# Performance work log

Measured on AMD Instinct MI355X. Metric: run time of the kernel, lower is better.

## Reference

```python
import math
import jax, jax.numpy as jnp
from jax import lax
import numpy as np

D_MODEL = 1024
BATCH = 4
SEQ = 8192
DEPTH = 2

CONV_WIDTH = D_MODEL // 4
CONV_KSIZE = 31
ML_HEADS = 4
ML_HEAD_DIM = D_MODEL // 16
ML_WIDTH = ML_HEADS * ML_HEAD_DIM
ML_QK_CONV = 4
ML_CHUNK = 128
DA_HEADS = 4
DA_QK_DIM = D_MODEL // 16
DA_V_DIM = 2 * DA_QK_DIM
DA_WIDTH = DA_HEADS * DA_V_DIM
Q_BLOCK = 128
D_FF = 4 * D_MODEL
SPLIT_SIZES = (CONV_WIDTH, CONV_WIDTH,
               2 * ML_WIDTH, ML_WIDTH, ML_WIDTH,
               ML_HEADS, ML_HEADS,
               DA_HEADS * 2 * DA_QK_DIM, DA_HEADS * 2 * DA_QK_DIM, DA_WIDTH)
SPLIT_POINTS = tuple(int(p) for p in np.cumsum(SPLIT_SIZES)[:-1])
D_IN_PROJ = sum(SPLIT_SIZES)
DEEPNORM_ALPHA = (2 * DEPTH) ** 0.25
DEEPNORM_BETA = (8 * DEPTH) ** -0.25
LN_EPS = 1e-5


def layer_norm(x, g, b=None):
    xf = x.astype(jnp.float32)
    mu = jnp.mean(xf, axis=-1, keepdims=True)
    var = jnp.mean(jnp.square(xf - mu), axis=-1, keepdims=True)
    y = ((xf - mu) * lax.rsqrt(var + LN_EPS)).astype(x.dtype) * g
    return y if b is None else y + b


def rms_norm(x, g):
    xf = x.astype(jnp.float32)
    y = xf * lax.rsqrt(jnp.mean(jnp.square(xf), axis=-1, keepdims=True) + LN_EPS)
    return y.astype(x.dtype) * g


def causal_depthwise_conv(x, w, b):
    ksize, ch = w.shape
    y = lax.conv_general_dilated(x, w[:, None, :].astype(x.dtype), window_strides=(1,),
                                 padding=((ksize - 1, 0),),
                                 dimension_numbers=('NWC', 'WIO', 'NWC'),
                                 feature_group_count=ch)
    return y + b


def mlstm_chunkwise(q, k, v, log_i, log_f):
    bsz, nh, s, dh = q.shape
    nc = s // ML_CHUNK
    f32 = jnp.float32
    q = q.astype(f32).reshape(bsz, nh, nc, ML_CHUNK, dh)
    k = (k.astype(f32) * dh ** -0.5).reshape(bsz, nh, nc, ML_CHUNK, dh)
    v = v.astype(f32).reshape(bsz, nh, nc, ML_CHUNK, dh)
    log_i = log_i.astype(f32).reshape(bsz, nh, nc, ML_CHUNK)
    log_f = log_f.astype(f32).reshape(bsz, nh, nc, ML_CHUNK)
    b = jnp.cumsum(log_f, axis=-1)
    g = b[..., -1]
    w_end = g[..., None] - b + log_i
    m_loc = jnp.max(w_end, axis=-1)
    p_end = jnp.exp(w_end - m_loc[..., None])
    c_loc = jnp.einsum('bhcsv,bhcsk->bhcvk', p_end[..., None] * v, k)
    n_loc = jnp.einsum('bhcs,bhcsk->bhck', p_end, k)

    def step(carry, xs):
        c, n, m = carry
        g_c, m_c, c_c, n_c = xs
        m_new = jnp.maximum(g_c + m, m_c)
        a = jnp.exp(g_c + m - m_new)
        e = jnp.exp(m_c - m_new)
        c_new = a[..., None, None] * c + e[..., None, None] * c_c
        n_new = a[..., None] * n + e[..., None] * n_c
        return (c_new, n_new, m_new), (c, n, m)

    init = (jnp.zeros((bsz, nh, dh, dh), f32), jnp.zeros((bsz, nh, dh), f32),
            jnp.zeros((bsz, nh), f32))
    xs = (jnp.moveaxis(g, 2, 0), jnp.moveaxis(m_loc, 2, 0),
          jnp.moveaxis(c_loc, 2, 0), jnp.moveaxis(n_loc, 2, 0))
    _, (c_prev, n_prev, m_prev) = lax.scan(step, init, xs)
    c_prev = jnp.moveaxis(c_prev, 0, 2)
    n_prev = jnp.moveaxis(n_prev, 0, 2)
    m_prev = jnp.moveaxis(m_prev, 0, 2)

    causal = jnp.tril(jnp.ones((ML_CHUNK, ML_CHUNK), dtype=bool))
    d = jnp.where(causal, b[..., :, None] - b[..., None, :] + log_i[..., None, :], -jnp.inf)
    inter = b + m_prev[..., None]
    m_pos = jnp.maximum(inter, jnp.max(d, axis=-1))
    a_inter = jnp.exp(inter - m_pos)
    sc = jnp.einsum('bhcjd,bhcsd->bhcjs', q, k) * jnp.exp(d - m_pos[..., None])
    num = (a_inter[..., None] * jnp.einsum('bhcvk,bhcjk->bhcjv', c_prev, q)
           + jnp.einsum('bhcjs,bhcsv->bhcjv', sc, v))
    den = a_inter * jnp.einsum('bhck,bhcjk->bhcj', n_prev, q) + jnp.sum(sc, axis=-1)
    h = num / jnp.maximum(jnp.abs(den), jnp.exp(-m_pos))[..., None]
    return h.reshape(bsz, nh, s, dh)


def diff_attention(q, k, v, lam, norm_g):
    bsz, s, nh, _, dk = q.shape
    dv = v.shape[-1]
    nqb = s // Q_BLOCK
    scale = dk ** -0.5
    kh = k.transpose(0, 2, 3, 1, 4)
    vh = v.transpose(0, 2, 1, 3)
    qb = q.transpose(0, 2, 3, 1, 4).reshape(bsz, nh, 2, nqb, Q_BLOCK, dk).transpose(3, 0, 1, 2, 4, 5)
    kpos = jnp.arange(s)

    def block(args):
        q_blk, i = args
        sc = jnp.einsum('bhmqd,bhmkd->bhmqk', q_blk, kh).astype(jnp.float32) * scale
        qpos = i * Q_BLOCK + jnp.arange(Q_BLOCK)
        sc = jnp.where(kpos[None, :] <= qpos[:, None], sc, -jnp.inf)
        p = jax.nn.softmax(sc, axis=-1)
        w = p[:, :, 0] - lam * p[:, :, 1]
        return jnp.einsum('bhqk,bhkv->bhqv', w.astype(vh.dtype), vh)

    o = lax.map(block, (qb, jnp.arange(nqb)))
    o = o.transpose(1, 0, 3, 2, 4).reshape(bsz, s, nh, dv)
    return rms_norm(o, norm_g)


def hybrid_mixer(x, w_in, b_igate, b_fgate, conv_dw_w, conv_dw_b, conv_ln_g, conv_ln_b,
                 conv_pw_w, conv_pw_b, ml_conv_w, ml_conv_b, ml_norm_g,
                 lam_q1, lam_k1, lam_q2, lam_k2, da_norm_g, w_out, lambda_init):
    bsz, s, _ = x.shape
    u = x @ w_in
    (c_a, c_g, m_qk, m_v, m_o, m_i, m_f, d_q, d_k, d_v) = jnp.split(u, SPLIT_POINTS, axis=-1)

    y = c_a * jax.nn.sigmoid(c_g)
    y = causal_depthwise_conv(y, conv_dw_w, conv_dw_b)
    y = jax.nn.silu(layer_norm(y, conv_ln_g, conv_ln_b))
    y_conv = y @ conv_pw_w + conv_pw_b

    qk = jax.nn.silu(causal_depthwise_conv(m_qk, ml_conv_w, ml_conv_b))
    q_m, k_m = jnp.split(qk, 2, axis=-1)
    to_heads = lambda t: t.reshape(bsz, s, ML_HEADS, ML_HEAD_DIM).transpose(0, 2, 1, 3)
    log_i = (m_i + b_igate).astype(jnp.float32).transpose(0, 2, 1)
    log_f = jax.nn.log_sigmoid((m_f + b_fgate).astype(jnp.float32)).transpose(0, 2, 1)
    h = mlstm_chunkwise(to_heads(q_m), to_heads(k_m), to_heads(m_v), log_i, log_f)
    h = h.transpose(0, 2, 1, 3).astype(x.dtype) * jax.nn.sigmoid(m_o).reshape(bsz, s, ML_HEADS, ML_HEAD_DIM)
    y_ml = layer_norm(h, ml_norm_g.reshape(ML_HEADS, ML_HEAD_DIM)).reshape(bsz, s, ML_WIDTH)

    lam = (jnp.exp(jnp.sum(lam_q1.astype(jnp.float32) * lam_k1.astype(jnp.float32)))
           - jnp.exp(jnp.sum(lam_q2.astype(jnp.float32) * lam_k2.astype(jnp.float32)))
           + lambda_init)
    y_da = diff_attention(d_q.reshape(bsz, s, DA_HEADS, 2, DA_QK_DIM),
                          d_k.reshape(bsz, s, DA_HEADS, 2, DA_QK_DIM),
                          d_v.reshape(bsz, s, DA_HEADS, DA_V_DIM), lam, da_norm_g)
    y_da = (y_da * (1.0 - lambda_init)).reshape(bsz, s, DA_WIDTH)

    return jnp.concatenate([y_conv, y_ml, y_da], axis=-1) @ w_out


def setup_inputs(seed: int = 0) -> dict:
    key = jax.random.key(seed)
    ks = jax.random.split(key, 26)
    L = DEPTH
    nrm = lambda k, shape, scale: jax.random.normal(k, shape, jnp.float32) * scale
    x = nrm(ks[0], (BATCH, SEQ, D_MODEL), 1.0)
    w_in = nrm(ks[1], (L, D_MODEL, D_IN_PROJ), D_MODEL ** -0.5)
    b_igate = nrm(ks[2], (L, ML_HEADS), 0.1)
    b_fgate = (jnp.broadcast_to(jnp.linspace(3.0, 6.0, ML_HEADS, dtype=jnp.float32), (L, ML_HEADS))
               + nrm(ks[3], (L, ML_HEADS), 0.01))
    conv_dw_w = nrm(ks[4], (L, CONV_KSIZE, CONV_WIDTH), CONV_KSIZE ** -0.5)
    conv_dw_b = nrm(ks[5], (L, CONV_WIDTH), 0.01)
    conv_ln_g = 1.0 + nrm(ks[6], (L, CONV_WIDTH), 0.01)
    conv_ln_b = nrm(ks[7], (L, CONV_WIDTH), 0.01)
    conv_pw_w = nrm(ks[8], (L, CONV_WIDTH, CONV_WIDTH), CONV_WIDTH ** -0.5 * DEEPNORM_BETA)
    conv_pw_b = nrm(ks[9], (L, CONV_WIDTH), 0.01)
    ml_conv_w = nrm(ks[10], (L, ML_QK_CONV, 2 * ML_WIDTH), ML_QK_CONV ** -0.5)
    ml_conv_b = nrm(ks[11], (L, 2 * ML_WIDTH), 0.01)
    ml_norm_g = 1.0 + nrm(ks[12], (L, ML_WIDTH), 0.01)
    lam_q1 = nrm(ks[13], (L, DA_QK_DIM), 0.1)
    lam_k1 = nrm(ks[14], (L, DA_QK_DIM), 0.1)
    lam_q2 = nrm(ks[15], (L, DA_QK_DIM), 0.1)
    lam_k2 = nrm(ks[16], (L, DA_QK_DIM), 0.1)
    da_norm_g = 1.0 + nrm(ks[17], (L, DA_V_DIM), 0.01)
    w_out = nrm(ks[18], (L, D_MODEL, D_MODEL), D_MODEL ** -0.5 * DEEPNORM_BETA)
    ln1_g = 1.0 + nrm(ks[19], (L, D_MODEL), 0.01)
    ln1_b = nrm(ks[20], (L, D_MODEL), 0.01)
    w_up = nrm(ks[21], (L, D_MODEL, D_FF), D_MODEL ** -0.5 * DEEPNORM_BETA)
    w_down = nrm(ks[22], (L, D_FF, D_MODEL), D_FF ** -0.5 * DEEPNORM_BETA)
    ln2_g = 1.0 + nrm(ks[23], (L, D_MODEL), 0.01)
    ln2_b = nrm(ks[24], (L, D_MODEL), 0.01)
    return {'x': x, 'w_in': w_in, 'b_igate': b_igate, 'b_fgate': b_fgate,
            'conv_dw_w': conv_dw_w, 'conv_dw_b': conv_dw_b, 'conv_ln_g': conv_ln_g,
            'conv_ln_b': conv_ln_b, 'conv_pw_w': conv_pw_w, 'conv_pw_b': conv_pw_b,
            'ml_conv_w': ml_conv_w, 'ml_conv_b': ml_conv_b, 'ml_norm_g': ml_norm_g,
            'lam_q1': lam_q1, 'lam_k1': lam_k1, 'lam_q2': lam_q2, 'lam_k2': lam_k2,
            'da_norm_g': da_norm_g, 'w_out': w_out, 'ln1_g': ln1_g, 'ln1_b': ln1_b,
            'w_up': w_up, 'w_down': w_down, 'ln2_g': ln2_g, 'ln2_b': ln2_b}


def reference(x, w_in, b_igate, b_fgate, conv_dw_w, conv_dw_b, conv_ln_g, conv_ln_b,
              conv_pw_w, conv_pw_b, ml_conv_w, ml_conv_b, ml_norm_g,
              lam_q1, lam_k1, lam_q2, lam_k2, da_norm_g, w_out, ln1_g, ln1_b,
              w_up, w_down, ln2_g, ln2_b):
    for l in range(DEPTH):
        lambda_init = 0.8 - 0.6 * math.exp(-0.3 * l)
        h = hybrid_mixer(x, w_in[l], b_igate[l], b_fgate[l], conv_dw_w[l], conv_dw_b[l],
                         conv_ln_g[l], conv_ln_b[l], conv_pw_w[l], conv_pw_b[l],
                         ml_conv_w[l], ml_conv_b[l], ml_norm_g[l],
                         lam_q1[l], lam_k1[l], lam_q2[l], lam_k2[l], da_norm_g[l],
                         w_out[l], lambda_init)
        x = layer_norm(DEEPNORM_ALPHA * x + h, ln1_g[l], ln1_b[l])
        h = jnp.square(jax.nn.relu(x @ w_up[l])) @ w_down[l]
        x = layer_norm(DEEPNORM_ALPHA * x + h, ln2_g[l], ln2_b[l])
    return x
```

## Files before the change

### kernel.hip

```cpp
#include <hip/hip_runtime.h>
#include <hip/hip_cooperative_groups.h>
#include <cstdio>
#include <cstdint>
#include <cmath>
namespace cg = cooperative_groups;
namespace pg8 {
#define PG8_LAS __attribute__((address_space(3)))
typedef unsigned short bf16_t;
typedef short bf16x8 __attribute__((ext_vector_type(8)));
typedef float f32x4 __attribute__((ext_vector_type(4)));
typedef unsigned u32x4 __attribute__((ext_vector_type(4)));
constexpr int BM = 256, BK = 64, HALF = 128, HTB = HALF * BK * 2  , STAGE_BYTES = 8 * HTB, NXCD = 8, WGM = 8;

__host__ __device__ __forceinline__ int lds_byte(int r, int c) { const int st = (r >> 4) * 2 + (c >> 5), rr = r & 15, cc = c & 31, ob = rr * 64 + cc * 2; return st * 1024 + (ob ^ (((ob >> 9) & 1) << 5)); }
__host__ __device__ __forceinline__ void stage_rc(int b, int& R, int& C) { const int st = b / 1024, sb = b % 1024, swz = sb ^ (((sb >> 9) & 1) << 5); R = (st >> 1) * 16 + swz / 64; C = (st & 1) * 32 + (swz % 64) / 2; }
__host__ __device__ __forceinline__ int perm32(int rho) { const int n = rho >> 4, i = rho & 15; return 8 * (i >> 2) + 4 * n + (i & 3); }

struct Unit { int pm, pn; };
struct Gemm { const bf16_t* A; const bf16_t* Bt; int M, N, K; };

struct StaticOrder {
    int nM, nN, nwg, G, c;
    __host__ __device__ void init(int M, int N, int G_, int c_) { nM = M / BM; nN = N / BM; nwg = nM * nN; G = G_; c = c_; }
    __host__ __device__ bool next(int i, Unit& u) const {
// ... 169 lines not shown
typedef float f32x4 __attribute__((ext_vector_type(4)));
typedef float f32x16 __attribute__((ext_vector_type(16)));
typedef unsigned u32x4 __attribute__((ext_vector_type(4)));
typedef unsigned u32x2 __attribute__((ext_vector_type(2)));

constexpr int BATCH = 4, SEQ = 8192, DM = 1024, M = BATCH * SEQ, NU = 3072, DFF = 4096, NIN = 3080;
constexpr float LN_EPS = 1e-5f;
constexpr float ALPHA = 1.4142135623730951f;
constexpr int NTHREADS = 512, NWAVES = 8;
constexpr int LDS_BYTES = 147456;

constexpr size_t MiB = 1u << 20;
constexpr size_t WS_CTL = 0, CTL_BYTES = 65536;
constexpr size_t WS_WIN = 2 * MiB, WS_WOUT = 14 * MiB, WS_WUP = 18 * MiB, WS_WDN = 34 * MiB, WS_PW = 50 * MiB, WS_WG = 50 * MiB + 512 * 1024;
constexpr size_t WS_G = 51 * MiB, WS_XB = 52 * MiB, WS_CAT = 116 * MiB, WS_U = 180 * MiB, WS_END = 436 * MiB;
constexpr size_t WS_CL = 372 * MiB, WS_CP = 392 * MiB, WS_MS = 402 * MiB;

constexpr int UC_CA = 0, UC_CG = 256, UC_MQK = 512, UC_MV = 1024, UC_MO = 1280, UC_DQ = 1536, UC_DK = 2048, UC_DV = 2560;

struct Args { const float* in[25]; float* out; unsigned char* ws; };

__device__ __forceinline__ float wave_sum(float v) {
#pragma unroll
    for (int o = 1; o < 64; o <<= 1) v += __shfl_xor(v, o);
    return v;
}
__device__ __forceinline__ unsigned pk_bf16(float lo, float hi) { typedef float f2 __attribute__((ext_vector_type(2))); typedef __bf16 b2 __attribute__((ext_vector_type(2))); f2 v = {lo, hi}; b2 b = __builtin_convertvector(v, b2); return __builtin_bit_cast(unsigned, b); }
__device__ __forceinline__ float bf_lo(unsigned u) { return __uint_as_float(u << 16); }
__device__ __forceinline__ float bf_hi(unsigned u) { return __uint_as_float(u & 0xffff0000u); }
__device__ __forceinline__ float bf2f(bf16_t h) { return __uint_as_float(((unsigned)h) << 16); }
__device__ __forceinline__ bf16_t f2bf(float f) { return (bf16_t)(pk_bf16(f, 0.f) & 0xffffu); }
__device__ __forceinline__ float sigmoidf_(float x) { return 1.f / (1.f + __expf(-x)); }
#define LDS_WAIT() asm volatile("s_waitcnt lgkmcnt(0)" ::: "memory")
__device__ __forceinline__ f32x4 mfma16(bf16x8 a, bf16x8 b, f32x4 c) { return __builtin_amdgcn_mfma_f32_16x16x32_bf16(a, b, c, 0, 0, 0); }
__device__ __forceinline__ f32x16 mfma32(bf16x8 a, bf16x8 b, f32x16 c) { return __builtin_amdgcn_mfma_f32_32x32x16_bf16(a, b, c, 0, 0, 0); }
__device__ __forceinline__ int crow(int r, int hi) { return (r & 3) + 8 * (r >> 2) + 4 * hi; }

__device__ __forceinline__ void transpose_item(const float* W, int ldw, int k0, int nsrc0, bf16_t* WT, int ldt, int ndst0, LAS float* scr, int lane) {
#pragma unroll 8
    for (int i = 0; i < 32; ++i) { const int kk = 2 * i + (lane >> 5); scr[kk * 33 + (lane & 31)] = W[(size_t)(k0 + kk) * ldw + nsrc0 + (lane & 31)]; }
    LDS_WAIT();
    const int c = lane & 7;
#pragma unroll
    for (int j = 0; j < 4; ++j) { const int n = (lane >> 3) + 8 * j; const LAS float* s = scr + (8 * c) * 33 + n;
        u32x4 o; o.x = pk_bf16(s[0 * 33], s[1 * 33]); o.y = pk_bf16(s[2 * 33], s[3 * 33]); o.z = pk_bf16(s[4 * 33], s[5 * 33]); o.w = pk_bf16(s[6 * 33], s[7 * 33]);
        *(u32x4*)(WT + (size_t)(ndst0 + n) * ldt + k0 + 8 * c) = o; }
    LDS_WAIT();
}

template <bool DO_LN, bool DO_GATES>
__device__ __forceinline__ void row_pass(const float* src, float* dstf, bf16_t* dstb, const float* g, const float* bt, const float* Wg, float* G, int gw, int ngw, int lane) {
    for (int m = gw; m < M; m += ngw) {
        const f32x4* xr = (const f32x4*)(src + (size_t)m * DM) + lane;
        f32x4 v[4];
#pragma unroll
        for (int j = 0; j < 4; ++j) v[j] = xr[64 * j];
        if (DO_LN) {
            float s = 0.f;
#pragma unroll
            for (int j = 0; j < 4; ++j) s += (v[j].x + v[j].y) + (v[j].z + v[j].w);
            const float mean = wave_sum(s) * (1.f / DM); float s2 = 0.f;
#pragma unroll
            for (int j = 0; j < 4; ++j) { v[j] = v[j] - mean; s2 += (v[j].x * v[j].x + v[j].y * v[j].y) + (v[j].z * v[j].z + v[j].w * v[j].w); }
            const float rstd = 1.f / sqrtf(wave_sum(s2) * (1.f / DM) + LN_EPS);
            f32x4* of = (f32x4*)(dstf + (size_t)m * DM) + lane;
#pragma unroll
            for (int j = 0; j < 4; ++j) { const f32x4 gg = ((const f32x4*)g)[lane + 64 * j], bb = ((const f32x4*)bt)[lane + 64 * j]; v[j] = v[j] * rstd * gg + bb; of[64 * j] = v[j]; }
        }
        u32x2* ob = (u32x2*)(dstb + (size_t)m * DM) + lane;
#pragma unroll
        for (int j = 0; j < 4; ++j) { u32x2 w; w.x = pk_bf16(v[j].x, v[j].y); w.y = pk_bf16(v[j].z, v[j].w); ob[64 * j] = w; }
        if (DO_GATES) {
            float keep = 0.f;
#pragma unroll
            for (int jg = 0; jg < 8; ++jg) { float s = 0.f;
#pragma unroll
                for (int j = 0; j < 4; ++j) { const f32x4 w = ((const f32x4*)(Wg + jg * DM))[lane + 64 * j]; s += (v[j].x * w.x + v[j].y * w.y) + (v[j].z * w.z + v[j].w * w.w); }
                s = wave_sum(s); if (lane == jg) keep = s; }
            if (lane < 8) G[(size_t)m * 8 + lane] = keep;
        }
    }
}

constexpr int AT_KB = 64 * 272, AT_VB = 64 * 256, AT_BUF = AT_KB + AT_VB;
__device__ __forceinline__ void attn_unit(LAS unsigned char* lds, const bf16_t* U, bf16_t* CAT, int b, int h, int qb, float lam, float out_scale, const float* gnorm, int tid) {
    asm volatile("" : "+v"(tid));
    const int lane = tid & 63, wid = __builtin_amdgcn_readfirstlane(tid >> 6), r32 = lane & 31, hi = lane >> 5;
    const int mp = wid >> 2, wq = wid & 3;
    const size_t rowbase = (size_t)b * SEQ;
    const int q0 = qb * 128 + wq * 32, qpos = q0 + r32;
    bf16x8 qf[4];
    { const bf16_t* qptr = U + (rowbase + qpos) * NU + UC_DQ + h * 128 + mp * 64 + hi * 8;
#pragma unroll
      for (int d0 = 0; d0 < 4; ++d0) qf[d0] = *(const bf16x8*)(qptr + 16 * d0); }
    const int nt = 2 * qb + 2;
    const bf16_t* kg = U + rowbase * NU + UC_DK + h * 128;
    const bf16_t* vg = U + rowbase * NU + UC_DV + h * 128;
    u32x4 kr[2], vr[2];
#define A_GLOAD(t) do { _Pragma("unroll") for (int i_ = 0; i_ < 2; ++i_) { const int c_ = tid + 512 * i_, row_ = c_ >> 4, ch_ = c_ & 15; \
        kr[i_] = *(const u32x4*)(kg + (size_t)(64 * (t) + row_) * NU + ch_ * 8); vr[i_] = *(const u32x4*)(vg + (size_t)(64 * (t) + row_) * NU + ch_ * 8); } } while (0)
#define A_LSTORE(bs) do { _Pragma("unroll") for (int i_ = 0; i_ < 2; ++i_) { const int c_ = tid + 512 * i_, row_ = c_ >> 4, ch_ = c_ & 15; \
        *(LAS u32x4*)(lds + (bs) * AT_BUF + row_ * 272 + ch_ * 16) = kr[i_]; \
        *(LAS u32x4*)(lds + (bs) * AT_BUF + AT_KB + ((row_ >> 3) * 4 + (ch_ >> 2)) * 512 + (row_ & 7) * 64 + (ch_ & 3) * 16) = vr[i_]; } } while (0)
    f32x16 o[4];
#pragma unroll
    for (int k = 0; k < 4; ++k)
#pragma unroll
        for (int r = 0; r < 16; ++r) o[k][r] = 0.f;
    float m_run = -INFINITY, l_run = 0.f;
    const float C = 0.125f * 1.4426950408889634f;
    const int vboff = (4 * hi + ((lane & 15) >> 2)) * 64 + ((lane >> 4) & 1) * 32 + (lane & 3) * 8;
    A_GLOAD(0); A_LSTORE(0); __syncthreads();
    for (int t = 0; t < nt; ++t) {
        if (t + 1 < nt) A_GLOAD(t + 1);
        if (64 * t <= q0 + 31) {
            const LAS unsigned char* Kb = lds + (t & 1) * AT_BUF; const LAS unsigned char* Vb = Kb + AT_KB;
            f32x16 s0, s1;
#pragma unroll
            for (int r = 0; r < 16; ++r) { s0[r] = 0.f; s1[r] = 0.f; }
#pragma unroll
            for (int d0 = 0; d0 < 4; ++d0) {
                const bf16x8 k0f = *(const LAS bf16x8*)(Kb + r32 * 272 + (mp * 64 + 16 * d0 + 8 * hi) * 2);
                const bf16x8 k1f = *(const LAS bf16x8*)(Kb + (r32 + 32) * 272 + (mp * 64 + 16 * d0 + 8 * hi) * 2);
                s0 = mfma32(k0f, qf[d0], s0); s1 = mfma32(k1f, qf[d0], s1);
            }
#pragma unroll
            for (int r = 0; r < 16; ++r) { s0[r] *= C; s1[r] *= C; }
            if (64 * t + 63 > q0) {
#pragma unroll
                for (int r = 0; r < 16; ++r) { const int key = 64 * t + crow(r, hi); if (key > qpos) s0[r] = -INFINITY; if (key + 32 > qpos) s1[r] = -INFINITY; }
            }
            float mx = fmaxf(s0[0], s1[0]);
#pragma unroll
            for (int r = 1; r < 16; ++r) mx = fmaxf(mx, fmaxf(s0[r], s1[r]));
            mx = fmaxf(mx, __shfl_xor(mx, 32));
            if (__any(mx > m_run + 8.f)) {
                const float mn = fmaxf(m_run, mx); const float f = exp2f(m_run - mn); m_run = mn; l_run *= f;
#pragma unroll
                for (int k = 0; k < 4; ++k)
#pragma unroll
                    for (int r = 0; r < 16; ++r) o[k][r] *= f;
            }
            float ls = 0.f;
#pragma unroll
            for (int r = 0; r < 16; ++r) { s0[r] = exp2f(s0[r] - m_run); s1[r] = exp2f(s1[r] - m_run); ls += s0[r] + s1[r]; }
            l_run += ls;
            bf16x8 pf[4];
            { u32x4 w;
              w.x = pk_bf16(s0[0], s0[1]); w.y = pk_bf16(s0[2], s0[3]); w.z = pk_bf16(s0[4], s0[5]); w.w = pk_bf16(s0[6], s0[7]); pf[0] = __builtin_bit_cast(bf16x8, w);
              w.x = pk_bf16(s0[8], s0[9]); w.y = pk_bf16(s0[10], s0[11]); w.z = pk_bf16(s0[12], s0[13]); w.w = pk_bf16(s0[14], s0[15]); pf[1] = __builtin_bit_cast(bf16x8, w);
              w.x = pk_bf16(s1[0], s1[1]); w.y = pk_bf16(s1[2], s1[3]); w.z = pk_bf16(s1[4], s1[5]); w.w = pk_bf16(s1[6], s1[7]); pf[2] = __builtin_bit_cast(bf16x8, w);
              w.x = pk_bf16(s1[8], s1[9]); w.y = pk_bf16(s1[10], s1[11]); w.z = pk_bf16(s1[12], s1[13]); w.w = pk_bf16(s1[14], s1[15]); pf[3] = __builtin_bit_cast(bf16x8, w); }
            const LAS unsigned char* vb = Vb + vboff;
#pragma unroll
            for (int blk = 0; blk < 4; ++blk)
#pragma unroll
                for (int ks = 0; ks < 4; ++ks) {
                    const s16x4 lo = __builtin_bit_cast(s16x4, __builtin_amdgcn_ds_read_tr16_b64_v4i16((LAS s16x4*)(vb + ks * 4096 + blk * 512)));
                    const s16x4 hh = __builtin_bit_cast(s16x4, __builtin_amdgcn_ds_read_tr16_b64_v4i16((LAS s16x4*)(vb + ks * 4096 + blk * 512 + 2048)));
                    const bf16x8 vf = {lo[0], lo[1], lo[2], lo[3], hh[0], hh[1], hh[2], hh[3]};
                    o[blk] = mfma32(vf, pf[ks], o[blk]);
                }
        }
        if (t + 1 < nt) A_LSTORE((t + 1) & 1);
        __syncthreads();
    }
#undef A_GLOAD
#undef A_LSTORE
    l_run += __shfl_xor(l_run, 32);
    const float inv = 1.f / l_run;
    LAS float* X = (LAS float*)lds + wq * 4096 + lane;
    if (mp == 1) {
        const float sc = inv * lam;
#pragma unroll
        for (int k = 0; k < 4; ++k)
#pragma unroll
            for (int r = 0; r < 16; ++r) X[(k * 16 + r) * 64] = o[k][r] * sc;
    }
    __syncthreads();
    if (mp == 0) {
        float ss = 0.f;
#pragma unroll
        for (int k = 0; k < 4; ++k)
#pragma unroll
            for (int r = 0; r < 16; ++r) { const float v = o[k][r] * inv - X[(k * 16 + r) * 64]; o[k][r] = v; ss += v * v; }
        ss += __shfl_xor(ss, 32);
        const float rn = out_scale / sqrtf(ss * (1.f / 128.f) + LN_EPS);
        bf16_t* orow = CAT + (rowbase + qpos) * DM + 512 + h * 128;
#pragma unroll
        for (int k = 0; k < 4; ++k)
#pragma unroll
            for (int r4 = 0; r4 < 4; ++r4) { const int dv = 32 * k + 8 * r4 + 4 * hi; const f32x4 g4 = *(const f32x4*)(gnorm + dv);
                u32x2 w; w.x = pk_bf16(o[k][4 * r4 + 0] * rn * g4.x, o[k][4 * r4 + 1] * rn * g4.y); w.y = pk_bf16(o[k][4 * r4 + 2] * rn * g4.z, o[k][4 * r4 + 3] * rn * g4.w);
                *(u32x2*)(orow + dv) = w; }
    }
    __syncthreads();
}

__device__ __forceinline__ void conv_unit(LAS unsigned char* lds, const bf16_t* U, bf16_t* CAT, int ct, const float* dw_w, const float* dw_b, const float* ln_g, const float* ln_b,
                                          const bf16_t* PwT, const float* pw_b, int tid) {
    asm volatile("" : "+v"(tid));
    const int lane = tid & 63, wid = __builtin_amdgcn_readfirstlane(tid >> 6);
    const int t0 = ct * 64, pos0 = t0 & (SEQ - 1);
    LAS float* Y = (LAS float*)lds;
    for (int id = tid; id < 94 * 32; id += NTHREADS) {
        const int r = id >> 5, c8 = id & 31; const int pos = pos0 - 30 + r;
        f32x4 y0 = {0.f, 0.f, 0.f, 0.f}, y1 = {0.f, 0.f, 0.f, 0.f};
        if (pos >= 0) {
            const bf16_t* up = U + (size_t)(t0 - 30 + r) * NU + 8 * c8;
            const u32x4 a = *(const u32x4*)(up + UC_CA), g = *(const u32x4*)(up + UC_CG);
            y0.x = bf_lo(a.x) * sigmoidf_(bf_lo(g.x)); y0.y = bf_hi(a.x) * sigmoidf_(bf_hi(g.x)); y0.z = bf_lo(a.y) * sigmoidf_(bf_lo(g.y)); y0.w = bf_hi(a.y) * sigmoidf_(bf_hi(g.y));
            y1.x = bf_lo(a.z) * sigmoidf_(bf_lo(g.z)); y1.y = bf_hi(a.z) * sigmoidf_(bf_hi(g.z)); y1.z = bf_lo(a.w) * sigmoidf_(bf_lo(g.w)); y1.w = bf_hi(a.w) * sigmoidf_(bf_hi(g.w));
        }
        *(LAS f32x4*)(Y + r * 256 + 8 * c8) = y0; *(LAS f32x4*)(Y + r * 256 + 8 * c8 + 4) = y1;
    }
    __syncthreads();
    f32x4 acc[8];
    { const f32x4 bias = *(const f32x4*)(dw_b + 4 * lane);
#pragma unroll
      for (int j = 0; j < 8; ++j) acc[j] = bias; }
#pragma unroll 1
    for (int tp = 0; tp < 31; ++tp) {
        const f32x4 w = *(const f32x4*)(dw_w + tp * 256 + 4 * lane);
        const LAS f32x4* yp = (const LAS f32x4*)(Y + (8 * wid + tp) * 256 + 4 * lane);
#pragma unroll
        for (int j = 0; j < 8; ++j) acc[j] += w * yp[j * 64];
    }
    { const f32x4 gg = *(const f32x4*)(ln_g + 4 * lane), bb = *(const f32x4*)(ln_b + 4 * lane);
#pragma unroll
      for (int j = 0; j < 8; ++j) {
        const float mean = wave_sum((acc[j].x + acc[j].y) + (acc[j].z + acc[j].w)) * (1.f / 256.f);
        f32x4 d = acc[j] - mean;
        const float var = wave_sum((d.x * d.x + d.y * d.y) + (d.z * d.z + d.w * d.w)) * (1.f / 256.f);
        const float rstd = 1.f / sqrtf(var + LN_EPS);
        d = d * rstd * gg + bb;
        d.x = d.x * sigmoidf_(d.x); d.y = d.y * sigmoidf_(d.y); d.z = d.z * sigmoidf_(d.z); d.w = d.w * sigmoidf_(d.w);
        acc[j] = d; } }
    __syncthreads();
    LAS unsigned char* At = lds;
#pragma unroll
    for (int j = 0; j < 8; ++j) { u32x2 w; w.x = pk_bf16(acc[j].x, acc[j].y); w.y = pk_bf16(acc[j].z, acc[j].w); *(LAS u32x2*)(At + (8 * wid + j) * 528 + lane * 8) = w; }
    __syncthreads();
    const int fr = lane & 15, fq = lane >> 4;
    f32x4 c[4][2];
#pragma unroll
    for (int mb = 0; mb < 4; ++mb)
#pragma unroll
        for (int nb = 0; nb < 2; ++nb) c[mb][nb] = (f32x4){0.f, 0.f, 0.f, 0.f};
#pragma unroll
    for (int ks = 0; ks < 8; ++ks) {
        bf16x8 bf[2], af[4];
// ... 215 lines not shown
            { const f32x4 b0 = *(const f32x4*)(cb + c0), b1 = *(const f32x4*)(cb + c0 + 4); y[0] = b0.x; y[1] = b0.y; y[2] = b0.z; y[3] = b0.w; y[4] = b1.x; y[5] = b1.y; y[6] = b1.z; y[7] = b1.w; }
#pragma unroll
            for (int tp = 0; tp < 4; ++tp) {
                const u32x4 x = *(const LAS u32x4*)(lds + S3_P + (j + tp) * 272 + c * 16);
                const f32x4 w0 = *(const f32x4*)(cw + tp * 512 + c0), w1 = *(const f32x4*)(cw + tp * 512 + c0 + 4);
                y[0] += w0.x * bf_lo(x.x); y[1] += w0.y * bf_hi(x.x); y[2] += w0.z * bf_lo(x.y); y[3] += w0.w * bf_hi(x.y);
                y[4] += w1.x * bf_lo(x.z); y[5] += w1.y * bf_hi(x.z); y[6] += w1.z * bf_lo(x.w); y[7] += w1.w * bf_hi(x.w);
            }
            const float sc = (c < 8) ? 1.f : 0.125f;
#pragma unroll
            for (int e = 0; e < 8; ++e) y[e] = y[e] * sigmoidf_(y[e]) * sc;
            u32x4 w; w.x = pk_bf16(y[0], y[1]); w.y = pk_bf16(y[2], y[3]); w.z = pk_bf16(y[4], y[5]); w.w = pk_bf16(y[6], y[7]);
            *(LAS u32x4*)(lds + ((c < 8) ? S3_Q : S3_K) + j * 144 + (c & 7) * 16) = w;
        }
    }
    __syncthreads();
    {   ML_LAUNDER();
        const int j = 16 * wid + fr;
        bf16x8 qfr[2];
#pragma unroll
        for (int ks = 0; ks < 2; ++ks) qfr[ks] = *(const LAS bf16x8*)(lds + S3_Q + j * 144 + (32 * ks + 8 * fq) * 2);
        const float rowt = sROW[j]; float rs = 0.f;
#pragma unroll
        for (int sb = 0; sb < 8; ++sb) {
            f32x4 sacc = {0.f, 0.f, 0.f, 0.f};
#pragma unroll
            for (int ks = 0; ks < 2; ++ks) { const bf16x8 kf = *(const LAS bf16x8*)(lds + S3_K + (16 * sb + fr) * 144 + (32 * ks + 8 * fq) * 2); sacc = mfma16(kf, qfr[ks], sacc); }
            const int s0 = 16 * sb + 4 * fq; float p[4];
#pragma unroll
            for (int e = 0; e < 4; ++e) { const int s = s0 + e; const float v = sacc[e] * __expf(rowt + sCOL[s]); p[e] = (s <= j) ? v : 0.f; rs += p[e]; }
            u32x2 w; w.x = pk_bf16(p[0], p[1]); w.y = pk_bf16(p[2], p[3]);
            *(LAS u32x2*)(lds + S3_P + j * 272 + s0 * 2) = w;
        }
        rs += __shfl_xor(rs, 16); rs += __shfl_xor(rs, 32);
        if (fq == 0) sRS[j] = rs;
    }
    LDS_WAIT();
    {   ML_LAUNDER();
        f32x4 acc[5];
#pragma unroll
        for (int vb = 0; vb < 5; ++vb) acc[vb] = (f32x4){0.f, 0.f, 0.f, 0.f};
#pragma unroll
        for (int ks = 0; ks < 2; ++ks) {
            const bf16x8 qa = *(const LAS bf16x8*)(lds + S3_Q + (16 * wid + fr) * 144 + (32 * ks + 8 * fq) * 2);
#pragma unroll
            for (int vb = 0; vb < 5; ++vb) { const bf16x8 cf = *(const LAS bf16x8*)(lds + S3_CB + (16 * vb + fr) * 144 + (32 * ks + 8 * fq) * 2); acc[vb] = mfma16(qa, cf, acc[vb]); }
        }
        const int jb = 16 * wid + 4 * fq;
        float ai[4], den[4];
#pragma unroll
        for (int e = 0; e < 4; ++e) ai[e] = sAI[jb + e];
#pragma unroll
        for (int vb = 0; vb < 5; ++vb)
#pragma unroll
            for (int e = 0; e < 4; ++e) acc[vb][e] *= ai[e];
#pragma unroll
        for (int e = 0; e < 4; ++e) { const float nq = __shfl(acc[4][e], lane & 48); den[e] = nq + sRS[jb + e]; den[e] = fmaxf(fabsf(den[e]), sEN[jb + e]); }
#pragma unroll
        for (int ks = 0; ks < 4; ++ks) {
            const bf16x8 pa = *(const LAS bf16x8*)(lds + S3_P + (16 * wid + fr) * 272 + (32 * ks + 8 * fq) * 2);
#pragma unroll
            for (int vb = 0; vb < 4; ++vb) { const bf16x8 vf = *(const LAS bf16x8*)(lds + S3_VT + (16 * vb + fr) * 272 + (32 * ks + 8 * fq) * 2); acc[vb] = mfma16(pa, vf, acc[vb]); }
        }
#pragma unroll
        for (int e = 0; e < 4; ++e) {
            const size_t row = row0 + jb + e;
            float hv[4]; float s = 0.f;
#pragma unroll
            for (int vb = 0; vb < 4; ++vb) { const float og = sigmoidf_(bf2f(U[row * NU + UC_MO + 64 * h + 16 * vb + fr])); hv[vb] = acc[vb][e] / den[e] * og; s += hv[vb]; }
            s += __shfl_xor(s, 1); s += __shfl_xor(s, 2); s += __shfl_xor(s, 4); s += __shfl_xor(s, 8);
            const float mean = s * (1.f / 64.f); float q = 0.f;
#pragma unroll
            for (int vb = 0; vb < 4; ++vb) { hv[vb] -= mean; q += hv[vb] * hv[vb]; }
            q += __shfl_xor(q, 1); q += __shfl_xor(q, 2); q += __shfl_xor(q, 4); q += __shfl_xor(q, 8);
            const float rstd = 1.f / sqrtf(q * (1.f / 64.f) + LN_EPS);
#pragma unroll
            for (int vb = 0; vb < 4; ++vb) CAT[row * DM + 256 + 64 * h + 16 * vb + fr] = f2bf(hv[vb] * rstd * ng[64 * h + 16 * vb + fr]);
        }
    }
    __syncthreads();
}

template <int l> __device__ __forceinline__ void run_layer(const Args& args, LAS unsigned char* lds, cg::grid_group& grid) {
    const int tid = threadIdx.x, lane = tid & 63, wid = __builtin_amdgcn_readfirstlane(tid >> 6);
    const int G = gridDim.x, bx = blockIdx.x;
    const int gw = bx * NWAVES + wid, ngw = G * NWAVES;
    unsigned char* ws = args.ws;
    unsigned* ctl = (unsigned*)(ws + WS_CTL);
    bf16_t* WinT = (bf16_t*)(ws + WS_WIN); bf16_t* WoT = (bf16_t*)(ws + WS_WOUT); bf16_t* WupT = (bf16_t*)(ws + WS_WUP); bf16_t* WdT = (bf16_t*)(ws + WS_WDN);
    bf16_t* PwT = (bf16_t*)(ws + WS_PW); float* Wg = (float*)(ws + WS_WG); float* Gt = (float*)(ws + WS_G);
    bf16_t* XB = (bf16_t*)(ws + WS_XB); bf16_t* CAT = (bf16_t*)(ws + WS_CAT); bf16_t* Ub = (bf16_t*)(ws + WS_U); bf16_t* HID = (bf16_t*)(ws + WS_U);
    float* out = args.out;
    const float* x_in = args.in[0];
        {
            pg8::Gemm g{XB, WinT + (size_t)l * NU * DM, M, NU, DM}; pg8::StaticOrder S; S.init(M, NU, G, bx);
            pg8::EpiBf16<0> E{Ub, NU};
            pg8::gemm_phase<pg8::EpiBf16<0>, pg8::StaticOrder, true, true>(lds, g, S, E);
        }
        grid.sync();
        {
            const float lam = ((const float*)ctl)[128 + l];
            const float linit = 0.8f - 0.6f * expf(-0.3f * (float)l);
            LAS int* sitem = (LAS int*)(lds + 140 * 1024);
            constexpr int N_S1 = 1024, N_SC = 16, N_AT = 1024, N_S3 = 1024, N_CV = 512;
            constexpr int E_S1 = N_S1, E_SC = E_S1 + N_SC, E_AT = E_SC + N_AT, E_S3 = E_AT + N_S3, E_CV = E_S3 + N_CV;
            float* CLb = (float*)(ws + WS_CL); bf16_t* CPb = (bf16_t*)(ws + WS_CP); float* MSb = (float*)(ws + WS_MS);
            unsigned* cnt1 = ctl + 1024 + l * 1024; unsigned* flag2 = ctl + 4096 + l * 1024;
#define FETCH_ITEM() do { if (tid == 0) sitem[0] = (int)atomicAdd(ctl + 64 * l, 1u); __syncthreads(); item = sitem[0]; __syncthreads(); } while (0)
            int item; FETCH_ITEM();
            while (item < E_S1) {
                const int bh = item & 15, ch = item >> 4;
                ml_stage1(lds, Ub, Gt, CLb, MSb, cnt1 + 64 * bh, bh, ch, args.in[2] + l * 4, args.in[3] + l * 4, args.in[10] + l * 2048, args.in[11] + l * 512, tid);
                FETCH_ITEM();
            }
            while (item < E_SC) {
                const int bh = item - E_S1;
                ml_scan(CLb, CPb, MSb, cnt1 + 64 * bh, flag2 + 64 * bh, bh, tid);
                FETCH_ITEM();
            }
            while (item < E_AT) {
                const int idx = item - E_SC; const int qb = 63 - (idx >> 4), bh = idx & 15;
                attn_unit(lds, Ub, CAT, bh >> 2, bh & 3, qb, lam, 1.f - linit, args.in[17] + l * 128, tid);
                FETCH_ITEM();
            }
            while (item < E_S3) {
                const int idx = item - E_AT; const int bh = idx & 15, ch = idx >> 4;
                ml_stage3(lds, Ub, Gt, CPb, MSb, flag2 + 64 * bh, CAT, bh, ch, args.in[2] + l * 4, args.in[3] + l * 4, args.in[10] + l * 2048, args.in[11] + l * 512, args.in[12] + l * 256, tid);
                FETCH_ITEM();
            }
            while (item < E_CV) {
                conv_unit(lds, Ub, CAT, item - E_S3, args.in[4] + l * 31 * 256, args.in[5] + l * 256, args.in[6] + l * 256, args.in[7] + l * 256, PwT + (size_t)l * 65536, args.in[9] + l * 256, tid);
                FETCH_ITEM();
            }
#undef FETCH_ITEM
        }
        grid.sync();
        {
            pg8::Gemm g{CAT, WoT + (size_t)l * DM * DM, M, DM, DM}; pg8::StaticOrder S; S.init(M, DM, G, bx);
            pg8::EpiRes E{(l == 0) ? x_in : (const float*)out, out, DM, ALPHA};
            pg8::gemm_phase<pg8::EpiRes, pg8::StaticOrder, true, true>(lds, g, S, E);
        }
        grid.sync();
        row_pass<true, false>(out, out, XB, args.in[19] + l * DM, args.in[20] + l * DM, nullptr, nullptr, gw, ngw, lane);
        grid.sync();
        {
            pg8::Gemm g{XB, WupT + (size_t)l * DFF * DM, M, DFF, DM}; pg8::StaticOrder S; S.init(M, DFF, G, bx);
            pg8::EpiBf16<2> E{HID, DFF};
            pg8::gemm_phase<pg8::EpiBf16<2>, pg8::StaticOrder, true, true>(lds, g, S, E);
        }
        grid.sync();
        {
            pg8::Gemm g{HID, WdT + (size_t)l * DM * DFF, M, DM, DFF}; pg8::StaticOrder S; S.init(M, DM, G, bx);
            pg8::EpiRes E{(const float*)out, out, DM, ALPHA};
            pg8::gemm_phase<pg8::EpiRes, pg8::StaticOrder, true, true>(lds, g, S, E);
        }
        grid.sync();
        if (l == 0) row_pass<true, true>(out, out, XB, args.in[23] + l * DM, args.in[24] + l * DM, Wg + 8 * DM, Gt, gw, ngw, lane);
        else row_pass<true, false>(out, out, XB, args.in[23] + l * DM, args.in[24] + l * DM, nullptr, nullptr, gw, ngw, lane);
        if (l == 0) grid.sync();
}

__global__ void __launch_bounds__(NTHREADS) hymba_fwd(Args args) {
    extern __shared__ __attribute__((aligned(16))) unsigned char lds_raw[];
    LAS unsigned char* lds = (LAS unsigned char*)lds_raw;
    cg::grid_group grid = cg::this_grid();
    const int tid = threadIdx.x, lane = tid & 63, wid = __builtin_amdgcn_readfirstlane(tid >> 6);
    const int G = gridDim.x, bx = blockIdx.x;
    const int gw = bx * NWAVES + wid, ngw = G * NWAVES;
    unsigned char* ws = args.ws;
    unsigned* ctl = (unsigned*)(ws + WS_CTL);
    bf16_t* WinT = (bf16_t*)(ws + WS_WIN); bf16_t* WoT = (bf16_t*)(ws + WS_WOUT); bf16_t* WupT = (bf16_t*)(ws + WS_WUP); bf16_t* WdT = (bf16_t*)(ws + WS_WDN);
    bf16_t* PwT = (bf16_t*)(ws + WS_PW); float* Wg = (float*)(ws + WS_WG); float* Gt = (float*)(ws + WS_G);
    bf16_t* XB = (bf16_t*)(ws + WS_XB); bf16_t* CAT = (bf16_t*)(ws + WS_CAT); bf16_t* Ub = (bf16_t*)(ws + WS_U); bf16_t* HID = (bf16_t*)(ws + WS_U);
    float* out = args.out;
    const float* x_in = args.in[0];

    {
        LAS float* scr = (LAS float*)(lds + wid * 16384);
        constexpr int I_IN = 16 * 96, I_O = 16 * 32, I_UP = 16 * 128, I_DN = 64 * 32, I_PW = 4 * 8, I_L = I_IN + I_O + I_UP + I_DN + I_PW;
        for (int it = gw; it < 2 * I_L; it += ngw) {
            const int l = it / I_L; int r = it % I_L;
            if (r < I_IN) { const int kb = r / 96, nb = r % 96, n0 = 32 * nb; transpose_item(args.in[1] + (size_t)l * DM * NIN, NIN, 64 * kb, n0 + (n0 >= 1536 ? 8 : 0), WinT + (size_t)l * NU * DM, DM, n0, scr, lane); continue; } r -= I_IN;
            if (r < I_O) { const int kb = r / 32, nb = r % 32; transpose_item(args.in[18] + (size_t)l * DM * DM, DM, 64 * kb, 32 * nb, WoT + (size_t)l * DM * DM, DM, 32 * nb, scr, lane); continue; } r -= I_O;
            if (r < I_UP) { const int kb = r / 128, nb = r % 128; transpose_item(args.in[21] + (size_t)l * DM * DFF, DFF, 64 * kb, 32 * nb, WupT + (size_t)l * DFF * DM, DM, 32 * nb, scr, lane); continue; } r -= I_UP;
            if (r < I_DN) { const int kb = r / 32, nb = r % 32; transpose_item(args.in[22] + (size_t)l * DFF * DM, DM, 64 * kb, 32 * nb, WdT + (size_t)l * DM * DFF, DFF, 32 * nb, scr, lane); continue; } r -= I_DN;
            { const int kb = r / 8, nb = r % 8; transpose_item(args.in[8] + (size_t)l * 65536, 256, 64 * kb, 32 * nb, PwT + (size_t)l * 65536, 256, 32 * nb, scr, lane); }
        }
        for (int i = bx * NTHREADS + tid; i < 2 * 8 * DM; i += G * NTHREADS) { const int l = i >> 13, jg = (i >> 10) & 7, k = i & 1023; Wg[i] = args.in[1][(size_t)l * DM * NIN + (size_t)k * NIN + 1536 + jg]; }
        if (bx == 0 && wid == 0) {
#pragma unroll
            for (int l = 0; l < 2; ++l) {
                const float s1 = wave_sum(args.in[13][l * 64 + lane] * args.in[14][l * 64 + lane]);
                const float s2 = wave_sum(args.in[15][l * 64 + lane] * args.in[16][l * 64 + lane]);
                const float linit = 0.8f - 0.6f * expf(-0.3f * (float)l);
                if (lane == 0) ((float*)ctl)[128 + l] = expf(s1) - expf(s2) + linit;
            }
        }
    }
    grid.sync();
    row_pass<false, true>(x_in, nullptr, XB, nullptr, nullptr, Wg, Gt, gw, ngw, lane);
    grid.sync();

    run_layer<0>(args, lds, grid);
    run_layer<1>(args, lds, grid);
}

extern "C" void kernel_launch(void* const* d_in, const int* in_sizes, int n_in, void* d_out, int out_size, void* d_ws, size_t ws_size, hipStream_t stream) {
    static int grid = 0;
    if (grid == 0) {
        if (n_in != 25 || out_size != M * DM || ws_size < WS_END) { fprintf(stderr, "kernel_launch: unexpected shapes (n_in %d out %d ws %zu)\n", n_in, out_size, ws_size); grid = -1; return; }
        int dev = 0, cus = 0, per_cu = 0;
        hipGetDevice(&dev); hipDeviceGetAttribute(&cus, hipDeviceAttributeMultiprocessorCount, dev);
        if (hipFuncSetAttribute((const void*)hymba_fwd, hipFuncAttributeMaxDynamicSharedMemorySize, LDS_BYTES) != hipSuccess) { fprintf(stderr, "kernel_launch: hipFuncSetAttribute failed\n"); grid = -1; return; }
        if (hipOccupancyMaxActiveBlocksPerMultiprocessor(&per_cu, (const void*)hymba_fwd, NTHREADS, LDS_BYTES) != hipSuccess || per_cu < 1) { fprintf(stderr, "kernel_launch: occupancy query failed (%d)\n", per_cu); per_cu = 1; }
        (void)hipGetLastError();
        grid = cus * per_cu;
        if (grid > 256) grid = 256;
    }
    if (grid < 0) return;
    hipMemsetAsync((char*)d_ws + WS_CTL, 0, CTL_BYTES, stream);
    Args a{};
    for (int i = 0; i < 25; ++i) a.in[i] = (const float*)d_in[i];
    a.out = (float*)d_out; a.ws = (unsigned char*)d_ws;
    void* kargs[] = {&a};
    hipError_t e = hipLaunchCooperativeKernel((const void*)hymba_fwd, dim3(grid), dim3(NTHREADS), kargs, LDS_BYTES, stream);
    if (e != hipSuccess) fprintf(stderr, "cooperative launch failed: %s (grid %d)\n", hipGetErrorString(e), grid);
}
```

Before: 4.602 ms.

## Software-pipeline QK^T one tile ahead in differential attention with split K/V buffers

```diff
diff --git a/kernel.hip b/kernel.hip
--- a/kernel.hip
+++ b/kernel.hip
@@ -275,7 +275,7 @@
     }
 }
 
-constexpr int AT_KB = 64 * 272, AT_VB = 64 * 256, AT_BUF = AT_KB + AT_VB;
+constexpr int AT_KB = 64 * 272, AT_VB = 64 * 256, AT_V0 = 2 * AT_KB;
 __device__ __forceinline__ void attn_unit(LAS unsigned char* lds, const bf16_t* U, bf16_t* CAT, int b, int h, int qb, float lam, float out_scale, const float* gnorm, int tid) {
     asm volatile("" : "+v"(tid));
     const int lane = tid & 63, wid = __builtin_amdgcn_readfirstlane(tid >> 6), r32 = lane & 31, hi = lane >> 5;
@@ -290,11 +290,15 @@
     const bf16_t* kg = U + rowbase * NU + UC_DK + h * 128;
     const bf16_t* vg = U + rowbase * NU + UC_DV + h * 128;
     u32x4 kr[2], vr[2];
-#define A_GLOAD(t) do { _Pragma("unroll") for (int i_ = 0; i_ < 2; ++i_) { const int c_ = tid + 512 * i_, row_ = c_ >> 4, ch_ = c_ & 15; \
-        kr[i_] = *(const u32x4*)(kg + (size_t)(64 * (t) + row_) * NU + ch_ * 8); vr[i_] = *(const u32x4*)(vg + (size_t)(64 * (t) + row_) * NU + ch_ * 8); } } while (0)
-#define A_LSTORE(bs) do { _Pragma("unroll") for (int i_ = 0; i_ < 2; ++i_) { const int c_ = tid + 512 * i_, row_ = c_ >> 4, ch_ = c_ & 15; \
-        *(LAS u32x4*)(lds + (bs) * AT_BUF + row_ * 272 + ch_ * 16) = kr[i_]; \
-        *(LAS u32x4*)(lds + (bs) * AT_BUF + AT_KB + ((row_ >> 3) * 4 + (ch_ >> 2)) * 512 + (row_ & 7) * 64 + (ch_ & 3) * 16) = vr[i_]; } } while (0)
+#define A_GLOADK(t) do { _Pragma("unroll") for (int i_ = 0; i_ < 2; ++i_) { const int c_ = tid + 512 * i_, row_ = c_ >> 4, ch_ = c_ & 15; kr[i_] = *(const u32x4*)(kg + (size_t)(64 * (t) + row_) * NU + ch_ * 8); } } while (0)
+#define A_GLOADV(t) do { _Pragma("unroll") for (int i_ = 0; i_ < 2; ++i_) { const int c_ = tid + 512 * i_, row_ = c_ >> 4, ch_ = c_ & 15; vr[i_] = *(const u32x4*)(vg + (size_t)(64 * (t) + row_) * NU + ch_ * 8); } } while (0)
+#define A_STOREK(bs) do { _Pragma("unroll") for (int i_ = 0; i_ < 2; ++i_) { const int c_ = tid + 512 * i_, row_ = c_ >> 4, ch_ = c_ & 15; *(LAS u32x4*)(lds + (bs) * AT_KB + row_ * 272 + ch_ * 16) = kr[i_]; } } while (0)
+#define A_STOREV(bs) do { _Pragma("unroll") for (int i_ = 0; i_ < 2; ++i_) { const int c_ = tid + 512 * i_, row_ = c_ >> 4, ch_ = c_ & 15; \
+        *(LAS u32x4*)(lds + AT_V0 + (bs) * AT_VB + ((row_ >> 3) * 4 + (ch_ >> 2)) * 512 + (row_ & 7) * 64 + (ch_ & 3) * 16) = vr[i_]; } } while (0)
+#define A_QK(S0, S1, bs) do { const LAS unsigned char* Kb_ = lds + (bs) * AT_KB + r32 * 272 + (mp * 64 + 8 * hi) * 2; \
+        _Pragma("unroll") for (int r_ = 0; r_ < 16; ++r_) { S0[r_] = 0.f; S1[r_] = 0.f; } \
+        _Pragma("unroll") for (int d0 = 0; d0 < 4; ++d0) { const bf16x8 k0f = *(const LAS bf16x8*)(Kb_ + d0 * 32); const bf16x8 k1f = *(const LAS bf16x8*)(Kb_ + 32 * 272 + d0 * 32); \
+            S0 = mfma32(k0f, qf[d0], S0); S1 = mfma32(k1f, qf[d0], S1); } } while (0)
     f32x16 o[4];
 #pragma unroll
     for (int k = 0; k < 4; ++k)
@@ -303,63 +307,65 @@
     float m_run = -INFINITY, l_run = 0.f;
     const float C = 0.125f * 1.4426950408889634f;
     const int vboff = (4 * hi + ((lane & 15) >> 2)) * 64 + ((lane >> 4) & 1) * 32 + (lane & 3) * 8;
-    A_GLOAD(0); A_LSTORE(0); __syncthreads();
+    A_GLOADK(0); A_GLOADV(0); A_STOREK(0); A_STOREV(0); A_GLOADK(1); A_STOREK(1); __syncthreads();
+    f32x16 sc0, sc1, sn0, sn1;
+    A_QK(sc0, sc1, 0);
     for (int t = 0; t < nt; ++t) {
-        if (t + 1 < nt) A_GLOAD(t + 1);
+        if (t + 2 < nt) A_GLOADK(t + 2);
+        if (t + 1 < nt) A_GLOADV(t + 1);
+        const bool act_next = (t + 1 < nt) && (64 * (t + 1) <= q0 + 31);
+        if (act_next) A_QK(sn0, sn1, (t + 1) & 1);
         if (64 * t <= q0 + 31) {
-            const LAS unsigned char* Kb = lds + (t & 1) * AT_BUF; const LAS unsigned char* Vb = Kb + AT_KB;
-            f32x16 s0, s1;
-#pragma unroll
-            for (int r = 0; r < 16; ++r) { s0[r] = 0.f; s1[r] = 0.f; }
-#pragma unroll
-            for (int d0 = 0; d0 < 4; ++d0) {
-                const bf16x8 k0f = *(const LAS bf16x8*)(Kb + r32 * 272 + (mp * 64 + 16 * d0 + 8 * hi) * 2);
-                const bf16x8 k1f = *(const LAS bf16x8*)(Kb + (r32 + 32) * 272 + (mp * 64 + 16 * d0 + 8 * hi) * 2);
-                s0 = mfma32(k0f, qf[d0], s0); s1 = mfma32(k1f, qf[d0], s1);
-            }
-#pragma unroll
-            for (int r = 0; r < 16; ++r) { s0[r] *= C; s1[r] *= C; }
             if (64 * t + 63 > q0) {
 #pragma unroll
-                for (int r = 0; r < 16; ++r) { const int key = 64 * t + crow(r, hi); if (key > qpos) s0[r] = -INFINITY; if (key + 32 > qpos) s1[r] = -INFINITY; }
-            }
-            float mx = fmaxf(s0[0], s1[0]);
-#pragma unroll
-            for (int r = 1; r < 16; ++r) mx = fmaxf(mx, fmaxf(s0[r], s1[r]));
-            mx = fmaxf(mx, __shfl_xor(mx, 32));
+                for (int r = 0; r < 16; ++r) { const int key = 64 * t + crow(r, hi); if (key > qpos) sc0[r] = -INFINITY; if (key + 32 > qpos) sc1[r] = -INFINITY; }
+            }
+            float mxa = __builtin_fmaxf(__builtin_fmaxf(sc0[0], sc0[1]), sc1[0]), mxb = __builtin_fmaxf(__builtin_fmaxf(sc0[2], sc0[3]), sc1[1]);
+            mxa = __builtin_fmaxf(__builtin_fmaxf(mxa, sc1[2]), sc1[3]);
+#pragma unroll
+            for (int r = 4; r < 16; r += 4) { mxa = __builtin_fmaxf(__builtin_fmaxf(mxa, sc0[r]), sc0[r + 1]); mxb = __builtin_fmaxf(__builtin_fmaxf(mxb, sc0[r + 2]), sc0[r + 3]);
+                mxa = __builtin_fmaxf(__builtin_fmaxf(mxa, sc1[r]), sc1[r + 1]); mxb = __builtin_fmaxf(__builtin_fmaxf(mxb, sc1[r + 2]), sc1[r + 3]); }
+            float mx = __builtin_fmaxf(mxa, mxb) * C;
+            mx = __builtin_fmaxf(mx, __shfl_xor(mx, 32));
             if (__any(mx > m_run + 8.f)) {
-                const float mn = fmaxf(m_run, mx); const float f = exp2f(m_run - mn); m_run = mn; l_run *= f;
+                const float mn = __builtin_fmaxf(m_run, mx); const float f = __builtin_amdgcn_exp2f(m_run - mn); m_run = mn; l_run *= f;
 #pragma unroll
                 for (int k = 0; k < 4; ++k)
 #pragma unroll
                     for (int r = 0; r < 16; ++r) o[k][r] *= f;
             }
-            float ls = 0.f;
-#pragma unroll
-            for (int r = 0; r < 16; ++r) { s0[r] = exp2f(s0[r] - m_run); s1[r] = exp2f(s1[r] - m_run); ls += s0[r] + s1[r]; }
-            l_run += ls;
+            const float nm = -m_run;
+            float ls0 = 0.f, ls1 = 0.f;
+#pragma unroll
+            for (int r = 0; r < 16; ++r) { sc0[r] = __builtin_amdgcn_exp2f(__builtin_fmaf(sc0[r], C, nm)); sc1[r] = __builtin_amdgcn_exp2f(__builtin_fmaf(sc1[r], C, nm)); ls0 += sc0[r]; ls1 += sc1[r]; }
+            l_run += ls0 + ls1;
             bf16x8 pf[4];
             { u32x4 w;
-              w.x = pk_bf16(s0[0], s0[1]); w.y = pk_bf16(s0[2], s0[3]); w.z = pk_bf16(s0[4], s0[5]); w.w = pk_bf16(s0[6], s0[7]); pf[0] = __builtin_bit_cast(bf16x8, w);
-              w.x = pk_bf16(s0[8], s0[9]); w.y = pk_bf16(s0[10], s0[11]); w.z = pk_bf16(s0[12], s0[13]); w.w = pk_bf16(s0[14], s0[15]); pf[1] = __builtin_bit_cast(bf16x8, w);
-              w.x = pk_bf16(s1[0], s1[1]); w.y = pk_bf16(s1[2], s1[3]); w.z = pk_bf16(s1[4], s1[5]); w.w = pk_bf16(s1[6], s1[7]); pf[2] = __builtin_bit_cast(bf16x8, w);
-              w.x = pk_bf16(s1[8], s1[9]); w.y = pk_bf16(s1[10], s1[11]); w.z = pk_bf16(s1[12], s1[13]); w.w = pk_bf16(s1[14], s1[15]); pf[3] = __builtin_bit_cast(bf16x8, w); }
-            const LAS unsigned char* vb = Vb + vboff;
-#pragma unroll
-            for (int blk = 0; blk < 4; ++blk)
-#pragma unroll
-                for (int ks = 0; ks < 4; ++ks) {
+              w.x = pk_bf16(sc0[0], sc0[1]); w.y = pk_bf16(sc0[2], sc0[3]); w.z = pk_bf16(sc0[4], sc0[5]); w.w = pk_bf16(sc0[6], sc0[7]); pf[0] = __builtin_bit_cast(bf16x8, w);
+              w.x = pk_bf16(sc0[8], sc0[9]); w.y = pk_bf16(sc0[10], sc0[11]); w.z = pk_bf16(sc0[12], sc0[13]); w.w = pk_bf16(sc0[14], sc0[15]); pf[1] = __builtin_bit_cast(bf16x8, w);
+              w.x = pk_bf16(sc1[0], sc1[1]); w.y = pk_bf16(sc1[2], sc1[3]); w.z = pk_bf16(sc1[4], sc1[5]); w.w = pk_bf16(sc1[6], sc1[7]); pf[2] = __builtin_bit_cast(bf16x8, w);
+              w.x = pk_bf16(sc1[8], sc1[9]); w.y = pk_bf16(sc1[10], sc1[11]); w.z = pk_bf16(sc1[12], sc1[13]); w.w = pk_bf16(sc1[14], sc1[15]); pf[3] = __builtin_bit_cast(bf16x8, w); }
+            const LAS unsigned char* vb = lds + AT_V0 + (t & 1) * AT_VB + vboff;
+#pragma unroll
+            for (int ks = 0; ks < 4; ++ks)
+#pragma unroll
+                for (int blk = 0; blk < 4; ++blk) {
                     const s16x4 lo = __builtin_bit_cast(s16x4, __builtin_amdgcn_ds_read_tr16_b64_v4i16((LAS s16x4*)(vb + ks * 4096 + blk * 512)));
                     const s16x4 hh = __builtin_bit_cast(s16x4, __builtin_amdgcn_ds_read_tr16_b64_v4i16((LAS s16x4*)(vb + ks * 4096 + blk * 512 + 2048)));
                     const bf16x8 vf = {lo[0], lo[1], lo[2], lo[3], hh[0], hh[1], hh[2], hh[3]};
                     o[blk] = mfma32(vf, pf[ks], o[blk]);
                 }
         }
-        if (t + 1 < nt) A_LSTORE((t + 1) & 1);
+        if (act_next) { sc0 = sn0; sc1 = sn1; }
+        if (t + 2 < nt) A_STOREK(t & 1);
+        if (t + 1 < nt) A_STOREV((t + 1) & 1);
         __syncthreads();
     }
-#undef A_GLOAD
-#undef A_LSTORE
+#undef A_GLOADK
+#undef A_GLOADV
+#undef A_STOREK
+#undef A_STOREV
+#undef A_QK
     l_run += __shfl_xor(l_run, 32);
     const float inv = 1.f / l_run;
     LAS float* X = (LAS float*)lds + wq * 4096 + lane;
@@ -741,9 +747,8 @@
 }
 
 template <int l> __device__ __forceinline__ void run_layer(const Args& args, LAS unsigned char* lds, cg::grid_group& grid) {
-    const int tid = threadIdx.x, lane = tid & 63, wid = __builtin_amdgcn_readfirstlane(tid >> 6);
     const int G = gridDim.x, bx = blockIdx.x;
-    const int gw = bx * NWAVES + wid, ngw = G * NWAVES;
+#define PHASE_IDS() int tid = threadIdx.x; asm volatile("" : "+v"(tid)); const int lane = tid & 63, wid = __builtin_amdgcn_readfirstlane(tid >> 6); const int gw = bx * NWAVES + wid, ngw = G * NWAVES; (void)lane; (void)gw; (void)ngw
     unsigned char* ws = args.ws;
     unsigned* ctl = (unsigned*)(ws + WS_CTL);
     bf16_t* WinT = (bf16_t*)(ws + WS_WIN); bf16_t* WoT = (bf16_t*)(ws + WS_WOUT); bf16_t* WupT = (bf16_t*)(ws + WS_WUP); bf16_t* WdT = (bf16_t*)(ws + WS_WDN);
@@ -758,6 +763,7 @@
         }
         grid.sync();
         {
+            PHASE_IDS();
             const float lam = ((const float*)ctl)[128 + l];
             const float linit = 0.8f - 0.6f * expf(-0.3f * (float)l);
             LAS int* sitem = (LAS int*)(lds + 140 * 1024);
@@ -800,7 +806,7 @@
             pg8::gemm_phase<pg8::EpiRes, pg8::StaticOrder, true, true>(lds, g, S, E);
         }
         grid.sync();
-        row_pass<true, false>(out, out, XB, args.in[19] + l * DM, args.in[20] + l * DM, nullptr, nullptr, gw, ngw, lane);
+        { PHASE_IDS(); row_pass<true, false>(out, out, XB, args.in[19] + l * DM, args.in[20] + l * DM, nullptr, nullptr, gw, ngw, lane); }
         grid.sync();
         {
             pg8::Gemm g{XB, WupT + (size_t)l * DFF * DM, M, DFF, DM}; pg8::StaticOrder S; S.init(M, DFF, G, bx);
@@ -814,10 +820,12 @@
             pg8::gemm_phase<pg8::EpiRes, pg8::StaticOrder, true, true>(lds, g, S, E);
         }
         grid.sync();
-        if (l == 0) row_pass<true, true>(out, out, XB, args.in[23] + l * DM, args.in[24] + l * DM, Wg + 8 * DM, Gt, gw, ngw, lane);
-        else row_pass<true, false>(out, out, XB, args.in[23] + l * DM, args.in[24] + l * DM, nullptr, nullptr, gw, ngw, lane);
+        { PHASE_IDS();
+          if (l == 0) row_pass<true, true>(out, out, XB, args.in[23] + l * DM, args.in[24] + l * DM, Wg + 8 * DM, Gt, gw, ngw, lane);
+          else row_pass<true, false>(out, out, XB, args.in[23] + l * DM, args.in[24] + l * DM, nullptr, nullptr, gw, ngw, lane); }
         if (l == 0) grid.sync();
 }
+#undef PHASE_IDS
 
 __global__ void __launch_bounds__(NTHREADS) hymba_fwd(Args args) {
     extern __shared__ __attribute__((aligned(16))) unsigned char lds_raw[];
```

After: 4.277 ms. 7.1% less time.
